# Performance work log

Hardware: AMD Instinct MI355X
Metric: run time of the kernel (lower is better)

## Reference

```python
"""Hybrid decoder layer stack: parallel MoBA block-sparse attention and differential attention branches
merged by per-channel sigmoid gates, a squared-ReLU MLP channel mixer, sandwich RMSNorm around every
sub-layer, and gated per-layer input embeddings.

Inputs:  x (BATCH, SEQ, D_MODEL) float32 residual stream; p (DEPTH, BATCH, SEQ, 256) float32 per-layer inputs;
         per-layer parameters stacked along a leading DEPTH axis.
Output:  (BATCH, SEQ, D_MODEL) residual stream after DEPTH layers.
"""
import math
import jax, jax.numpy as jnp
from jax import lax
import numpy as np

D_MODEL = 2048
BATCH = 2
SEQ = 16384
DEPTH = 1

HEAD_DIM = 128
MOBA_HEADS = D_MODEL // (2 * HEAD_DIM)
MOBA_BLOCK = 256
MOBA_TOPK = 3
MOBA_Q_CHUNK = 64
DIFF_HEADS = D_MODEL // (4 * HEAD_DIM)
DIFF_V_DIM = 2 * HEAD_DIM
DIFF_Q_BLOCK = 128
ROT_DIM = HEAD_DIM // 4
ROPE_THETA = 500000.0
D_FF = 4 * D_MODEL
PLE_DIM = 256
NORM_EPS = 1e-6
MOBA_WIDTH = MOBA_HEADS * HEAD_DIM
DIFF_QK_WIDTH = DIFF_HEADS * 2 * HEAD_DIM
DIFF_V_WIDTH = DIFF_HEADS * DIFF_V_DIM
IN_WIDTH = 3 * MOBA_WIDTH + 2 * DIFF_QK_WIDTH + DIFF_V_WIDTH + 2 * D_MODEL


F32 = jnp.float32


def rmsnorm(x, g):
    xf = x.astype(F32)
    y = xf * lax.rsqrt(jnp.mean(xf * xf, axis=-1, keepdims=True) + NORM_EPS)
    return (y * g.astype(F32)).astype(x.dtype)


def partial_rope(x, pos_f):
    half = ROT_DIM // 2
    inv_freq = 1.0 / (ROPE_THETA ** (jnp.arange(half, dtype=F32) * 2.0 / ROT_DIM))
    ang = pos_f[:, None] * inv_freq[None, :]
    cos, sin = jnp.cos(ang), jnp.sin(ang)
    xf = x.astype(F32)
    x1 = xf[..., :half]
    x2 = xf[..., half:ROT_DIM]
    out = jnp.concatenate([x1 * cos - x2 * sin, x2 * cos + x1 * sin, xf[..., ROT_DIM:]], axis=-1)
    return out.astype(x.dtype)


def moba_attention(q, k, v):
    B, H, S, Dh = q.shape
    nb = -(-S // MOBA_BLOCK)
    topk = min(MOBA_TOPK, nb)
    pad = nb * MOBA_BLOCK - S
    k_p = jnp.pad(k, ((0, 0), (0, 0), (0, pad), (0, 0)))
    v_p = jnp.pad(v, ((0, 0), (0, 0), (0, pad), (0, 0)))
    k_blk = k_p.reshape(B, H, nb, MOBA_BLOCK, Dh)
    v_blk = v_p.reshape(B, H, nb, MOBA_BLOCK, Dh)
    k_mean = jnp.mean(k_blk.astype(F32), axis=3)
    nc = S // MOBA_Q_CHUNK
    q_ch = jnp.moveaxis(q.reshape(B, H, nc, MOBA_Q_CHUNK, Dh), 2, 0)
    bi = jnp.arange(B)[:, None, None, None]
    hi = jnp.arange(H)[None, :, None, None]
    blk_ids = jnp.arange(nb)
    scale = Dh ** -0.5

    def chunk(args):
        ci, qc = args
        q_start = ci * MOBA_Q_CHUNK
        cur = q_start // MOBA_BLOCK
        gate = jnp.einsum('bhqd,bhnd->bhqn', qc.astype(F32), k_mean)
        gate = jnp.where(blk_ids < cur, gate, -jnp.inf)
        _, idx = lax.top_k(gate, topk)
        valid = idx < cur
        k_sel = k_blk[bi, hi, idx]
        v_sel = v_blk[bi, hi, idx]
        s_sel = jnp.einsum('bhqd,bhqjkd->bhqjk', qc, k_sel).astype(F32) * scale
        s_sel = jnp.where(valid[..., None], s_sel, -jnp.inf)
        s_sel = s_sel.reshape(B, H, MOBA_Q_CHUNK, topk * MOBA_BLOCK)
        own0 = cur * MOBA_BLOCK
        k_own = lax.dynamic_slice_in_dim(k_p, own0, MOBA_BLOCK, axis=2)
        v_own = lax.dynamic_slice_in_dim(v_p, own0, MOBA_BLOCK, axis=2)
        s_own = jnp.einsum('bhqd,bhkd->bhqk', qc, k_own).astype(F32) * scale
        q_pos = q_start + jnp.arange(MOBA_Q_CHUNK)
        k_pos = own0 + jnp.arange(MOBA_BLOCK)
        s_own = jnp.where(k_pos[None, :] <= q_pos[:, None], s_own, -jnp.inf)
        probs = jax.nn.softmax(jnp.concatenate([s_sel, s_own], axis=-1), axis=-1).astype(v.dtype)
        p_sel = probs[..., :topk * MOBA_BLOCK].reshape(B, H, MOBA_Q_CHUNK, topk, MOBA_BLOCK)
        p_own = probs[..., topk * MOBA_BLOCK:]
        return (jnp.einsum('bhqjk,bhqjkd->bhqd', p_sel, v_sel)
                + jnp.einsum('bhqk,bhkd->bhqd', p_own, v_own))

    out = lax.map(chunk, (jnp.arange(nc), q_ch))
    return jnp.moveaxis(out, 0, 2).reshape(B, H, S, Dh)


def diff_attention(q, k, v, lam, sub_g, lambda_init):
    B, H, _, S, Dh = q.shape
    nq = S // DIFF_Q_BLOCK
    q_bl = jnp.moveaxis(q.reshape(B, H, 2, nq, DIFF_Q_BLOCK, Dh), 3, 0)
    k_pos = jnp.arange(S)
    scale = Dh ** -0.5

    def block(args):
        bidx, qb = args
        s = jnp.einsum('bhcqd,bhckd->bhcqk', qb, k).astype(F32) * scale
        q_pos = bidx * DIFF_Q_BLOCK + jnp.arange(DIFF_Q_BLOCK)
        s = jnp.where(k_pos[None, :] <= q_pos[:, None], s, -jnp.inf)
        pr = jax.nn.softmax(s, axis=-1)
        attn = (pr[:, :, 0] - lam * pr[:, :, 1]).astype(v.dtype)
        return jnp.einsum('bhqk,bhkd->bhqd', attn, v)

    out = lax.map(block, (jnp.arange(nq), q_bl))
    out = jnp.moveaxis(out, 0, 2).reshape(B, H, S, DIFF_V_DIM)
    return (rmsnorm(out, sub_g) * (1.0 - lambda_init)).astype(v.dtype)


def setup_inputs(seed: int = 0) -> dict:
    key = jax.random.key(seed)
    ks = jax.random.split(key, 24)
    n = lambda k_, shape, s: jax.random.normal(k_, shape, F32) * s
    gain = lambda k_, dim: 1.0 + 0.02 * jax.random.normal(k_, (DEPTH, dim), F32)
    return {
        "x": n(ks[0], (BATCH, SEQ, D_MODEL), 1.0),
        "p": n(ks[1], (DEPTH, BATCH, SEQ, PLE_DIM), 1.0),
        "w_in": n(ks[2], (DEPTH, D_MODEL, IN_WIDTH), D_MODEL ** -0.5),
        "w_br_moba": n(ks[3], (DEPTH, MOBA_WIDTH, D_MODEL), MOBA_WIDTH ** -0.5),
        "w_br_diff": n(ks[4], (DEPTH, DIFF_V_WIDTH, D_MODEL), DIFF_V_WIDTH ** -0.5),
        "w_out": n(ks[5], (DEPTH, D_MODEL, D_MODEL), D_MODEL ** -0.5),
        "lambda_q1": n(ks[6], (DEPTH, HEAD_DIM), 0.1),
        "lambda_k1": n(ks[7], (DEPTH, HEAD_DIM), 0.1),
        "lambda_q2": n(ks[8], (DEPTH, HEAD_DIM), 0.1),
        "lambda_k2": n(ks[9], (DEPTH, HEAD_DIM), 0.1),
        "diff_subln_g": gain(ks[10], DIFF_V_DIM),
        "g_mix_pre": gain(ks[11], D_MODEL),
        "g_mix_post": gain(ks[12], D_MODEL),
        "w_up": n(ks[13], (DEPTH, D_MODEL, D_FF), D_MODEL ** -0.5),
        "w_down": n(ks[14], (DEPTH, D_FF, D_MODEL), D_FF ** -0.5),
        "g_mlp_pre": gain(ks[15], D_MODEL),
        "g_mlp_post": gain(ks[16], D_MODEL),
        "w_ple_proj": n(ks[17], (DEPTH, PLE_DIM, D_MODEL), PLE_DIM ** -0.5),
        "w_ple_gate": n(ks[18], (DEPTH, D_MODEL, D_MODEL), D_MODEL ** -0.5),
        "g_ple_pre": gain(ks[19], D_MODEL),
        "g_ple_post": gain(ks[20], D_MODEL),
    }


def reference(x, p, w_in, w_br_moba, w_br_diff, w_out, lambda_q1, lambda_k1, lambda_q2, lambda_k2,
              diff_subln_g, g_mix_pre, g_mix_post, w_up, w_down, g_mlp_pre, g_mlp_post,
              w_ple_proj, w_ple_gate, g_ple_pre, g_ple_post):
    B, S, _ = x.shape
    pos_f = jnp.arange(S, dtype=F32)
    widths = [MOBA_WIDTH, MOBA_WIDTH, MOBA_WIDTH, DIFF_QK_WIDTH, DIFF_QK_WIDTH, DIFF_V_WIDTH, D_MODEL]
    split_points = [int(v) for v in np.cumsum(widths)]
    h = x
    for i in range(DEPTH):
        lambda_init = 0.8 - 0.6 * math.exp(-0.3 * i)
        u = rmsnorm(h, g_mix_pre[i])
        proj = u @ w_in[i]
        qa, ka, va, qb, kb, vb, ga, gb = jnp.split(proj, split_points, axis=-1)
        to_heads = lambda t: t.reshape(B, S, MOBA_HEADS, HEAD_DIM).transpose(0, 2, 1, 3)
        qa = partial_rope(to_heads(qa), pos_f)
        ka = partial_rope(to_heads(ka), pos_f)
        va = to_heads(va)
        oa = moba_attention(qa, ka, va)
        to_sub = lambda t: t.reshape(B, S, DIFF_HEADS, 2, HEAD_DIM).transpose(0, 2, 3, 1, 4)
        qb = partial_rope(to_sub(qb), pos_f)
        kb = partial_rope(to_sub(kb), pos_f)
        vb = vb.reshape(B, S, DIFF_HEADS, DIFF_V_DIM).transpose(0, 2, 1, 3)
        lam = (jnp.exp(jnp.sum(lambda_q1[i].astype(F32) * lambda_k1[i].astype(F32)))
               - jnp.exp(jnp.sum(lambda_q2[i].astype(F32) * lambda_k2[i].astype(F32)))
               + lambda_init)
        ob = diff_attention(qb, kb, vb, lam, diff_subln_g[i], lambda_init)
        ya = oa.transpose(0, 2, 1, 3).reshape(B, S, MOBA_WIDTH) @ w_br_moba[i]
        yb = ob.transpose(0, 2, 1, 3).reshape(B, S, DIFF_V_WIDTH) @ w_br_diff[i]
        mixed = jax.nn.sigmoid(ga) * ya + jax.nn.sigmoid(gb) * yb
        h = h + rmsnorm(mixed @ w_out[i], g_mix_post[i])
        u2 = rmsnorm(h, g_mlp_pre[i])
        ff = jnp.square(jax.nn.relu(u2 @ w_up[i])) @ w_down[i]
        h = h + rmsnorm(ff, g_mlp_post[i])
        gate = jax.nn.sigmoid(rmsnorm(h, g_ple_pre[i]) @ w_ple_gate[i])
        e = (p[i] @ w_ple_proj[i]) * gate
        h = h + rmsnorm(e, g_ple_post[i])
    return h
```

## Files before the change

kernel.hip:

```cpp
#include <hip/hip_runtime.h>
#include <hip/hip_bf16.h>
#include <cstdio>
#include <cstdint>
#include <cmath>
namespace pg8 {
#define PG8_LAS __attribute__((address_space(3)))
typedef unsigned short bf16_t;
typedef short bf16x8 __attribute__((ext_vector_type(8)));
typedef float f32x4 __attribute__((ext_vector_type(4)));
typedef unsigned u32x4 __attribute__((ext_vector_type(4)));
constexpr int BM = 256, BK = 64, HALF = 128, HTB = HALF * BK * 2  , STAGE_BYTES = 8 * HTB, NXCD = 8, WGM = 8;

__host__ __device__ __forceinline__ int lds_byte(int r, int c) { const int st = (r >> 4) * 2 + (c >> 5), rr = r & 15, cc = c & 31, ob = rr * 64 + cc * 2; return st * 1024 + (ob ^ (((ob >> 9) & 1) << 5)); }
__host__ __device__ __forceinline__ void stage_rc(int b, int& R, int& C) { const int st = b / 1024, sb = b % 1024, swz = sb ^ (((sb >> 9) & 1) << 5); R = (st >> 1) * 16 + swz / 64; C = (st & 1) * 32 + (swz % 64) / 2; }
__host__ __device__ __forceinline__ int perm32(int rho) { const int n = rho >> 4, i = rho & 15; return 8 * (i >> 2) + 4 * n + (i & 3); }

struct Unit { int pm, pn; };
struct Gemm { const bf16_t* A; const bf16_t* Bt; int M, N, K; };

struct StaticOrder {
    int nM, nN, nwg, G, c;
    __host__ __device__ void init(int M, int N, int G_, int c_) { nM = M / BM; nN = N / BM; nwg = nM * nN; G = G_; c = c_; }
    __host__ __device__ bool next(int i, Unit& u) const {
        const long L = (long)i * G + c; if (L >= nwg) return false;
// ... 331 lines not shown
        if ((t) + 1 < NT) { if constexpr (F32) { VMW(); SWRITE_KF(SB); SBAR(); SLOAD_F((const float*)Vh, KBASE((t) + 1)); }  \
                            else { SLOAD_H(Kh, Vh, KBASE((t) + 1)); } SBAR(); }                                               \
        pv_tile<VB, SK>(o, vb0, pa0, pa1, pa2, pa3, ACT((t) - 1)); MASKT(PX0, PX1, (t)); partialSM(PX0, PX1, m_reg, mnX, alX);                                        \
        __syncthreads();                                                                                                      \
        if ((t) + 1 < NT) { VMW(); if constexpr (F32) { SWRITE_VF(SB); SBAR(); if ((t) + 2 < NT) SLOAD_F((const float*)Kh, KBASE((t) + 2)); } \
                            else { SWRITE_H(SB); } }                                                                          \
        RESC(alX); __syncthreads(); } while (0)
    for (int t = 1; t + 1 < NT; t += 2) {
        HALF_STEP(pB0, pB1, mnB, alB, pA0, pA1, alA, t, 1, 0, 0);
        HALF_STEP(pA0, pA1, mnA, alA, pB0, pB1, alB, t + 1, 0, 1, 1);
    }
    const bool even = (NT & 1) == 0;
    if (even) { SBAR(); qkt<1, SK>(pB0, pB1, K_lds, r32, hi, S.qr, ACT(NT - 1)); SBAR(); }
#define QROW(e) (nxt.Q + (size_t)(wid * QBLK + r32) * D + ((e) >> 1) * 16 + hi * 8 + ((e) & 1) * 4)
    if constexpr (F32) { SLOAD_F((const float*)nxt.K, kbn); SBAR();
#pragma unroll
        for (int e = 0; e < 8; ++e) S.tq[e] = *(const f32x4*)QROW(e); }
    else { const size_t qrown_ = (size_t)(wid * QBLK + r32);
        SLOAD_H(nxt.K, nxt.V, kbn); SBAR();
#pragma unroll
        for (int d0 = 0; d0 < 8; ++d0) S.qr[d0] = load8<TIn>(nxt.Q + qrown_ * D + d0 * 16 + hi * 8); }
    SBAR();
    finishSM(pA0, pA1, alA, l_reg, pa0, pa1, pa2, pa3); SBAR();
    if constexpr (F32) {
#pragma unroll
        for (int e = 8; e < 16; ++e) S.tq[e] = *(const f32x4*)QROW(e); SBAR(); }
#undef QROW
    pv_tile<0, SK>(o, vb0, pa0, pa1, pa2, pa3, ACT(even ? NT - 2 : NT - 1));
    if (even) { MASKT(pB0, pB1, NT - 1); partialSM(pB0, pB1, m_reg, mnB, alB); __syncthreads(); RESC(alB);
        finishSM(pB0, pB1, alB, l_reg, pa0, pa1, pa2, pa3); SBAR(); pv_tile<1, SK>(o, vb0, pa0, pa1, pa2, pa3, ACT(NT - 1)); }
    SBAR(); SEAM_K0();
    if (hi == 0) li_l[r32] = l_reg; asm volatile("s_waitcnt lgkmcnt(0)" ::: "memory");
    float rli[16];
#pragma unroll
    for (int r = 0; r < 16; ++r) rli[r] = __builtin_amdgcn_rcpf(li_l[crow(r, hi)]);
    {
    int ld_ = cur.ldo; asm volatile("" : "+s"(ld_));
    TOut* Ow = cur.O + (size_t)(wid * QBLK) * ld_;
#pragma unroll
    for (int r = 0; r < 16; ++r) { const unsigned ro = (unsigned)crow(r, hi) * (unsigned)ld_ + (unsigned)r32;
#pragma unroll
        for (int d0 = 0; d0 < 4; ++d0) { const float v = o[d0][r] * rli[r];
            if constexpr (same_t<TOut, float>::v) { Ow[ro + d0 * 32] = v; }
            else { const float vn = __shfl_xor(v, 1);
                   if ((r32 & 1) == 0) *(unsigned*)(Ow + ro + d0 * 32) = cvtpk(v, vn); } } }
    }
    if constexpr (F32) {
#pragma unroll
        for (int d0 = 0; d0 < 8; ++d0) S.qr[d0] = pack8(S.tq[2 * d0], S.tq[2 * d0 + 1]); }
    __syncthreads();
#undef RESC
#undef KBASE
#undef ACT
#undef MASKT
#undef SEAM_K0
#undef HALF_STEP
}
#undef ROW
#undef VMW
#undef VMWN
#undef SLOAD_H
#undef SWRITE_HK
#undef SWRITE_HV
#undef SWRITE_H
#undef SLOAD_F
#undef SWRITE_KF
#undef SWRITE_VF


template <int KB>
__device__ __forceinline__ void qkt_r(f32x16& p0, f32x16& p1, const char* K_lds, int r32, int hi, const bf16x8* qr) {
    p0 = f32x16{}; p1 = f32x16{};
    const char* kb[4];
#pragma unroll
    for (int dd = 0; dd < 4; ++dd) kb[dd] = K_lds + KB * SHM_K + KSWZ(r32, (dd * 16 + hi * 8) * 2);
#pragma unroll
    for (int d0 = 0; d0 < 8; ++d0) { const char* a = kb[d0 & 3] + (d0 >> 2) * 128;
        bf16x8 b0 = *reinterpret_cast<const bf16x8*>(a);
        bf16x8 b1 = *reinterpret_cast<const bf16x8*>(a + 32 * 256);
        p0 = __builtin_amdgcn_mfma_f32_32x32x16_bf16(b0, qr[d0], p0, 0, 0, 0);
        p1 = __builtin_amdgcn_mfma_f32_32x32x16_bf16(b1, qr[d0], p1, 0, 0, 0); }
}
constexpr int MOBA_LDS_BYTES = 4 * SHM_V + 4 * SHM_K + NW * 64 * 4;
__device__ __forceinline__ void moba_block(const BlockRef<bf16, bf16>& cur, char* lds) {
    const int tid = threadIdx.x, wid = __builtin_amdgcn_readfirstlane(tid >> 6), lane = tid & 63, r32 = lane & 31, hi = lane >> 5;
    char* V_lds = lds; char* K_lds = lds + 4 * SHM_V;
    float* wsc = (float*)(lds + 4 * SHM_V + 4 * SHM_K) + wid * 64; float* li_l = wsc, * al_l = wsc + 32;
    const int sr = tid >> 4, sc = (tid & 15) * 8, vst0 = v_st(sr, sc), vst1 = v_st(32 + sr, sc), kws = KSWZ(sr, sc * 2);
    const int vb0 = (int)(uintptr_t)V_lds + v_rd_base(lane);
    bf16x8 qr[8];
    { const size_t qrow = (size_t)cur.rows[wid * QBLK + r32];
#pragma unroll
      for (int d0 = 0; d0 < 8; ++d0) qr[d0] = load8<bf16>(cur.Q + qrow * D + d0 * 16 + hi * 8); }
    bf16x8 sk0[4], sk1[4], sv0[4], sv1[4];
#pragma unroll
    for (int t = 0; t < 4; ++t) { const bf16* kp = cur.K + (size_t)(t * KVBLK + sr) * D + sc; const bf16* vp = cur.V + (size_t)(t * KVBLK + sr) * D + sc;
        sk0[t] = load8<bf16>(kp); sk1[t] = load8<bf16>(kp + 32 * D); sv0[t] = load8<bf16>(vp); sv1[t] = load8<bf16>(vp + 32 * D); }
    __syncthreads();
#pragma unroll
    for (int t = 0; t < 4; ++t) { *(bf16x8*)(K_lds + t * SHM_K + kws) = sk0[t]; *(bf16x8*)(K_lds + t * SHM_K + kws + 32 * 256) = sk1[t];
        *(bf16x8*)(V_lds + t * SHM_V + vst0) = sv0[t]; *(bf16x8*)(V_lds + t * SHM_V + vst1) = sv1[t]; }
    __syncthreads();
    float m_reg = -1e30f, l_reg = 0; f32x16 o[4] = {};
    const bool causal = cur.P0 == 0; const int qlo = wid * QBLK, qm = qlo + r32 - 4 * hi;
    f32x16 p0, p1; float mn, al; bf16x8 pa0, pa1, pa2, pa3;
#define RESCM(a) do { if (__any((a) < 1.f)) { if (hi == 0) al_l[r32] = (a); asm volatile("s_waitcnt lgkmcnt(0)" ::: "memory");              \
                      for (int d_ = 0; d_ < 4; ++d_) for (int r = 0; r < 16; ++r) o[d_][r] *= al_l[crow(r, hi)]; } } while (0)
#define MT(t) do { SBAR(); qkt_r<t>(p0, p1, K_lds, r32, hi, qr); if (causal && (t) * KVBLK + KVBLK - 1 > qlo) mask_tile(p0, p1, qm - (t) * KVBLK, 1u << 30);   \
        partialSM(p0, p1, m_reg, mn, al); RESCM(al); finishSM(p0, p1, al, l_reg, pa0, pa1, pa2, pa3); SBAR(); pv_tile<t, false>(o, vb0, pa0, pa1, pa2, pa3, true); } while (0)
    MT(0); MT(1); MT(2); MT(3);
#undef MT
#undef RESCM
    if (hi == 0) li_l[r32] = l_reg; asm volatile("s_waitcnt lgkmcnt(0)" ::: "memory");
    float rli[16];
#pragma unroll
    for (int r = 0; r < 16; ++r) rli[r] = __builtin_amdgcn_rcpf(li_l[crow(r, hi)]);
    { const int dme_ = cur.dst[wid * QBLK + r32]; if (hi == 0 && dme_ >= 0) { float2 st_; st_.x = m_reg; st_.y = l_reg; *(float2*)(cur.stat + 2 * (size_t)dme_) = st_; } }
#pragma unroll
    for (int r = 0; r < 16; ++r) { const int di_ = cur.dst[wid * QBLK + crow(r, hi)];
#pragma unroll
        for (int d0 = 0; d0 < 4; ++d0) { const float v = o[d0][r] * rli[r]; const float vn = __shfl_xor(v, 1);
            if ((r32 & 1) == 0 && di_ >= 0) *(unsigned*)(cur.O + (size_t)di_ * 128 + d0 * 32 + r32) = cvtpk(v, vn); } }
}
}
#include <hip/hip_cooperative_groups.h>
namespace cg = cooperative_groups;

constexpr int NWAVES = 8;
#ifndef MK_ONE_LAUNCH
#define MK_ONE_LAUNCH 1
#endif
constexpr int BATCH = 2, SEQ = 16384, T = BATCH * SEQ, DM = 2048, INW = 10240, DFF = 8192, PLE = 256;
constexpr int NH8 = 8;
constexpr float NORM_EPS = 1e-6f;
constexpr float LAMBDA_INIT = 0.2f;
constexpr int NPHASE = 19;

constexpr size_t MiB = 1u << 20;
constexpr size_t WS_ROPE = 1 * MiB;
constexpr size_t WS_KMEAN = 3 * MiB;
constexpr size_t WS_CNT = 0, WS_NBLK = 8192, WS_TAB = 65536;
constexpr size_t WS_BAR = 131072, WS_BAR_BYTES = 16384;
constexpr size_t WS_SEL = 4 * MiB;
constexpr int LSTR = 65536 + SEQ;
constexpr size_t WS_ROWL = 986 * MiB, WS_DSTL = 992 * MiB;
constexpr size_t WS_STATS = 1000 * MiB;
constexpr size_t WS_TOP = 1008 * MiB;
constexpr size_t WS_WIN = 8 * MiB, WS_WA = 48 * MiB, WS_WB = 52 * MiB, WS_WOUT = 56 * MiB, WS_WUP = 64 * MiB, WS_WDN = 96 * MiB, WS_WPG = 128 * MiB, WS_WPP = 136 * MiB;
constexpr size_t WS_PB = 138 * MiB;
constexpr size_t WS_XN = 154 * MiB;
constexpr size_t WS_OB = 154 * MiB;
constexpr size_t WS_QKV = 282 * MiB;
constexpr size_t SEC_ELEMS = (size_t)T * 1024;
constexpr size_t WS_SG = 666 * MiB;
constexpr size_t WS_OA = 922 * MiB;
constexpr size_t WS_MIX = 282 * MiB;
constexpr size_t WS_HID = 282 * MiB;
constexpr size_t WS_G3 = 282 * MiB;
constexpr size_t WS_XN3 = 410 * MiB;
constexpr size_t WS_Y = 794 * MiB;
constexpr size_t WS_END = 986 * MiB;
static_assert(WS_HID + (size_t)T * DFF * 2 <= WS_Y && WS_Y + (size_t)T * DM * 2 <= WS_OA && WS_OA + (size_t)T * 1024 * 2 == WS_END, "ws map");

constexpr int RING_BYTES = 131072, LDS_BYTES = 147456;

#define GAS __attribute__((address_space(1)))
#define LAS __attribute__((address_space(3)))
typedef unsigned short bf16;
typedef unsigned v4u __attribute__((ext_vector_type(4)));
typedef unsigned v2u __attribute__((ext_vector_type(2)));
typedef float f32x4 __attribute__((ext_vector_type(4)));
#define LDS_WAIT() asm volatile("s_waitcnt lgkmcnt(0)" ::: "memory")
__device__ __forceinline__ unsigned f2bf(float f) { unsigned u = __builtin_bit_cast(unsigned, f); return (u + 0x7fffu + ((u >> 16) & 1u)) >> 16; }
__device__ __forceinline__ unsigned pk2(float lo, float hi) { return f2bf(lo) | (f2bf(hi) << 16); }
__device__ __forceinline__ float bflo(unsigned w) { return __uint_as_float(w << 16); }
__device__ __forceinline__ float bfhi(unsigned w) { return __uint_as_float(w & 0xffff0000u); }
__device__ __forceinline__ float wave_sum(float v) {
#pragma unroll
    for (int o = 1; o < 64; o <<= 1) v += __shfl_xor(v, o);
    return v;
}
template <class Tv> __device__ __forceinline__ Tv ntload(const Tv* p) { return __builtin_nontemporal_load(p); }
template <class Tv> __device__ __forceinline__ void ntstore(Tv v, Tv* p) { __builtin_nontemporal_store(v, p); }
__device__ __forceinline__ float sigmoidf_(float x) { return __builtin_amdgcn_rcpf(1.0f + __expf(-x)); }

namespace pg8 {
template <int MODE> struct EpiT {
    static constexpr bool PERM = true, AFTER_DRAIN = false;
    bf16_t* O; int ldo; const bf16_t* G; int ldg;
    __device__ __forceinline__ void operator()(const f32x4 (&acc)[2][2][4][2], const Unit& u, int wr, int wc, int fr, int fq) const {
        const int row0 = u.pm * BM + wr * 64 + fr, col0 = u.pn * BM + wc * 32 + 8 * fq;
#pragma unroll
        for (int ai = 0; ai < 2; ++ai)
#pragma unroll
            for (int m = 0; m < 4; ++m) { const size_t r = (size_t)(row0 + ai * HALF + m * 16);
#pragma unroll
                for (int bj = 0; bj < 2; ++bj) { f32x4 v0 = acc[ai][bj][m][0], v1 = acc[ai][bj][m][1]; const int c = col0 + bj * HALF;
                    if (MODE == 1) {
#pragma unroll
                        for (int e = 0; e < 4; ++e) { float a = fmaxf(v0[e], 0.f), b = fmaxf(v1[e], 0.f); v0[e] = a * a; v1[e] = b * b; } }
                    if (MODE == 2) {
#pragma unroll
                        for (int e = 0; e < 4; ++e) { v0[e] = sigmoidf_(v0[e]); v1[e] = sigmoidf_(v1[e]); } }
                    if (MODE == 3 || MODE == 4) { const u32x4 g = *(const u32x4*)(G + r * ldg + c);
                        v0[0] *= bflo(g.x); v0[1] *= bfhi(g.x); v0[2] *= bflo(g.y); v0[3] *= bfhi(g.y); v1[0] *= bflo(g.z); v1[1] *= bfhi(g.z); v1[2] *= bflo(g.w); v1[3] *= bfhi(g.w); }
                    if (MODE == 4) { const u32x4 g = *(const u32x4*)(O + r * ldo + c);
// ... 328 lines not shown
            const double TWO_PI = 6.283185307179586476925286766559; double q = __builtin_rint(a / TWO_PI); double r = a - q * TWO_PI;
            const double r2 = r * r; double sn = 1.0, cs = 1.0;
            sn = 1.0 - r2 / (22.0 * 23.0); sn = 1.0 - r2 / (20.0 * 21.0) * sn; sn = 1.0 - r2 / (18.0 * 19.0) * sn; sn = 1.0 - r2 / (16.0 * 17.0) * sn; sn = 1.0 - r2 / (14.0 * 15.0) * sn; sn = 1.0 - r2 / (12.0 * 13.0) * sn;
            sn = 1.0 - r2 / (10.0 * 11.0) * sn; sn = 1.0 - r2 / (8.0 * 9.0) * sn; sn = 1.0 - r2 / (6.0 * 7.0) * sn; sn = 1.0 - r2 / (4.0 * 5.0) * sn; sn = 1.0 - r2 / (2.0 * 3.0) * sn; sn = r * sn;
            cs = 1.0 - r2 / (21.0 * 22.0); cs = 1.0 - r2 / (19.0 * 20.0) * cs; cs = 1.0 - r2 / (17.0 * 18.0) * cs; cs = 1.0 - r2 / (15.0 * 16.0) * cs; cs = 1.0 - r2 / (13.0 * 14.0) * cs; cs = 1.0 - r2 / (11.0 * 12.0) * cs;
            cs = 1.0 - r2 / (9.0 * 10.0) * cs; cs = 1.0 - r2 / (7.0 * 8.0) * cs; cs = 1.0 - r2 / (5.0 * 6.0) * cs; cs = 1.0 - r2 / (3.0 * 4.0) * cs; cs = 1.0 - r2 / (1.0 * 2.0) * cs;
            rope[(size_t)pos * 32 + k] = (float)cs; rope[(size_t)pos * 32 + 16 + k] = (float)sn; }
    }
    SEAM(0);
    if (IN(1)) {
        pg8::Gemm g{XN, Win_t, T, INW, DM}; pg8::StaticOrder S; S.init(T, INW, G, bx);
        pg8::EpiInProj E{QKV, SG, (const float*)rope, kmean};
        pg8::gemm_phase<pg8::EpiInProj, pg8::StaticOrder, true, true>(L, g, S, E);
    }
    SEAM(1);
    if (IN(3)) {
        LAS float* km = (LAS float*)L;
        const bf16* QA = QKV;
        for (int u = vcu; u < 16 * 64; u += G) {
            const int bh = u & 15, qb = u >> 4;
            __syncthreads();
            for (int i = tid; i < qb * 128 / 4; i += 512) *(LAS f32x4*)(km + i * 4) = *(const f32x4*)(kmean + (size_t)bh * 64 * 128 + i * 4);
            __syncthreads();
            const int row = tid >> 1, half = tid & 1;
            const bf16* qp = QA + ((size_t)bh * SEQ + (size_t)qb * 256 + row) * 128 + half * 64;
            float q[64];
#pragma unroll
            for (int i = 0; i < 8; ++i) { const v4u w = *(const v4u*)(qp + i * 8);
                q[8 * i + 0] = bflo(w.x); q[8 * i + 1] = bfhi(w.x); q[8 * i + 2] = bflo(w.y); q[8 * i + 3] = bfhi(w.y); q[8 * i + 4] = bflo(w.z); q[8 * i + 5] = bfhi(w.z); q[8 * i + 6] = bflo(w.w); q[8 * i + 7] = bfhi(w.w); }
            float g0 = -__builtin_inff(), g1 = g0, g2 = g0; int i0 = -1, i1 = -1, i2 = -1;
            for (int n = 0; n < qb; ++n) {
                const LAS float* kp = km + n * 128 + half * 64; float s = 0.f;
#pragma unroll
                for (int i = 0; i < 16; ++i) { const f32x4 kv = *(const LAS f32x4*)(kp + 4 * i); s += q[4 * i] * kv.x + q[4 * i + 1] * kv.y + q[4 * i + 2] * kv.z + q[4 * i + 3] * kv.w; }
                s += __shfl_xor(s, 1);
                if (s > g0) { g2 = g1; i2 = i1; g1 = g0; i1 = i0; g0 = s; i0 = n; }
                else if (s > g1) { g2 = g1; i2 = i1; g1 = s; i1 = n; }
                else if (s > g2) { g2 = s; i2 = n; }
            }
            if (half == 0) {
                const int grow = qb * 256 + row; int s0 = -1, s1 = -1, s2 = -1; int* cnt = (int*)(ws + WS_CNT) + bh * 64; float2* stt = (float2*)(ws + WS_STATS);
                float2 none; none.x = -1e30f; none.y = 0.f;
                if (i0 >= 0) s0 = atomicAdd(cnt + i0, 1); else stt[(size_t)(bh * 4 + 0) * SEQ + grow] = none;
                if (i1 >= 0) s1 = atomicAdd(cnt + i1, 1); else stt[(size_t)(bh * 4 + 1) * SEQ + grow] = none;
                if (i2 >= 0) s2 = atomicAdd(cnt + i2, 1); else stt[(size_t)(bh * 4 + 2) * SEQ + grow] = none;
                int4 rec; rec.x = (i0 & 255) | ((i1 & 255) << 8) | ((i2 & 255) << 16); rec.y = s0; rec.z = s1; rec.w = s2;
                ((int4*)(ws + WS_SEL))[(size_t)bh * SEQ + grow] = rec; }
        }
        __syncthreads();
    }
    SEAM(3);
    if (IN(4)) {
        LAS int* cn = (LAS int*)L; LAS int* offs = cn + 64;
        int* ROWL = (int*)(ws + WS_ROWL); int* DSTL = (int*)(ws + WS_DSTL);
        for (int u = vcu; u < 16 * 64; u += G) {
            const int bh = u & 15, chunk = u >> 4;
            __syncthreads();
            if (tid < 64) cn[tid] = ((const int*)(ws + WS_CNT))[bh * 64 + tid];
            __syncthreads();
            if (tid == 0) { int a = 0; for (int j = 0; j < 64; ++j) { offs[j] = a; a += (cn[j] + 255) & ~255; } offs[64] = a; }
            __syncthreads();
            int* rl = ROWL + (size_t)bh * LSTR; int* dl = DSTL + (size_t)bh * LSTR;
            if (tid < 256) { const int row = chunk * 256 + tid; const int4 rec = ((const int4*)(ws + WS_SEL))[(size_t)bh * SEQ + row];
                const int j0 = rec.x & 255, j1 = (rec.x >> 8) & 255, j2 = (rec.x >> 16) & 255;
                if (j0 != 255) { const int gp = offs[j0] + rec.y; rl[gp] = row; dl[gp] = (bh * 4 + 0) * SEQ + row; }
                if (j1 != 255) { const int gp = offs[j1] + rec.z; rl[gp] = row; dl[gp] = (bh * 4 + 1) * SEQ + row; }
                if (j2 != 255) { const int gp = offs[j2] + rec.w; rl[gp] = row; dl[gp] = (bh * 4 + 2) * SEQ + row; }
                rl[65536 + row] = row; dl[65536 + row] = (bh * 4 + 3) * SEQ + row; }
            if (chunk == 0) {
                for (int idx = tid; idx < 64 * 256; idx += 512) { const int j = idx >> 8, c = cn[j], pos = c + (idx & 255);
                    if (pos < ((c + 255) & ~255)) { rl[offs[j] + pos] = 0; dl[offs[j] + pos] = -1; } }
                if (tid == 0) { int k = 0; int2* tab = (int2*)(ws + WS_TAB) + bh * 256;
                    for (int j = 0; j < 64; ++j) { const int nb = (cn[j] + 255) >> 8; for (int b_ = 0; b_ < nb; ++b_) { if (k < 256) { int2 t; t.x = j; t.y = offs[j] + 256 * b_; tab[k] = t; } ++k; } }
                    ((int*)(ws + WS_NBLK))[bh] = k < 256 ? k : 256; }
            }
        }
        __syncthreads();
    }
    SEAM(4);
    if (IN(5)) {
        const int* nblk = (const int*)(ws + WS_NBLK);
        static_assert(swa::MOBA_LDS_BYTES <= LDS_BYTES - 64, "MoBA short-block LDS");
        int Lc = vcu; if (!moba_valid(Lc, nblk)) Lc = moba_next(Lc, G, nblk);
        for (; Lc < MOBA_ITEMS; Lc = moba_next(Lc, G, nblk)) { const ABlock cur = moba_ref(Lc, ws, out); swa::moba_block(cur, (char*)lds); }
        __syncthreads();
    }
    SEAM(5);
    if (IN(6)) {
        const float2* stt = (const float2*)(ws + WS_STATS); const bf16* PART = (const bf16*)out; constexpr float C2 = 1.4426950408889634f * 0.08838834764831845f;
        for (int u0 = gw; u0 < 16 * SEQ; u0 += 4 * NGW) {
            float2 st[4][4]; unsigned pw[4][4];
#pragma unroll
            for (int k = 0; k < 4; ++k) { const int u = u0 + k * NGW, bh = u >> 14, row = u & (SEQ - 1);
#pragma unroll
                for (int s_ = 0; s_ < 4; ++s_) { const size_t di = (size_t)(bh * 4 + s_) * SEQ + row; st[k][s_] = stt[di]; pw[k][s_] = ntload((const unsigned*)(PART + di * 128 + lane * 2)); } }
#pragma unroll
            for (int k = 0; k < 4; ++k) { const int u = u0 + k * NGW, bh = u >> 14, row = u & (SEQ - 1);
                float M = -1e30f;
#pragma unroll
                for (int s_ = 0; s_ < 4; ++s_) if (st[k][s_].y > 0.f) M = fmaxf(M, st[k][s_].x);
                float a0 = 0.f, a1 = 0.f, den = 0.f;
#pragma unroll
                for (int s_ = 0; s_ < 4; ++s_) { const bool ok = st[k][s_].y > 0.f; const float w = ok ? st[k][s_].y * __builtin_amdgcn_exp2f((st[k][s_].x - M) * C2) : 0.f;
                    a0 += ok ? w * bflo(pw[k][s_]) : 0.f; a1 += ok ? w * bfhi(pw[k][s_]) : 0.f; den += w; }
                const float inv = 1.0f / den;
                *(unsigned*)(OAB + ((size_t)(bh >> 3) * SEQ + row) * 2048 + (bh & 7) * 128 + lane * 2) = pk2(a0 * inv, a1 * inv); } }
    }
    SEAM(6);
    if (IN(7)) {
        constexpr int NITEM = 32 * 32;
        int Lc = vcu;
        if (Lc < NITEM) {
            int head = Lc >> 5, xx = Lc & 31, pass = 0;
            ABlock cur = attn_ref(head, xx, ws, out);
            swa::Seam<swa::bf16> S;
            swa::causal_swa_prime<swa::bf16, swa::bf16>(cur, SEQ, (char*)lds, S);
            for (;;) {
                const bool more_pass = pass == 0, more_item = Lc + G < NITEM, last = !more_pass && !more_item;
                int headn = head, xn = xx, passn = pass + 1, Ln = Lc;
                if (!more_pass) { passn = 0; Ln = more_item ? Lc + G : Lc; headn = Ln >> 5; xn = Ln & 31; }
                const int qbn = passn ? 63 - xn : xn;
                ABlock nxt = cur;
                if (!last) nxt = attn_ref(headn, qbn, ws, out);
                swa::causal_swa_block<swa::bf16, swa::bf16>(cur, nxt, SEQ, SEQ, (char*)lds, S);
                if (last) break;
                cur = nxt; head = headn; xx = xn; pass = passn; Lc = Ln;
            }
        }
        __syncthreads();
    }
    SEAM(7);
    if (IN(8)) {
        float lam;
        { const float* q1 = args.in[6]; const float* k1 = args.in[7]; const float* q2 = args.in[8]; const float* k2 = args.in[9];
          const float s1 = wave_sum(q1[lane] * k1[lane] + q1[lane + 64] * k1[lane + 64]), s2 = wave_sum(q2[lane] * k2[lane] + q2[lane + 64] * k2[lane + 64]);
          lam = __expf(s1) - __expf(s2) + LAMBDA_INIT; }
        const bf16* AD = (const bf16*)out; const float* sg = args.in[10];
        const f32x4 gg = *(const f32x4*)(sg + lane * 4);
        for (int u0 = gw; u0 < T * 4; u0 += 4 * NGW) {
            v2u w0[4], w1[4];
#pragma unroll
            for (int k = 0; k < 4; ++k) { const int u = u0 + k * NGW, t = u >> 2, hd = u & 3; const bf16* a = AD + (size_t)t * 4096 + hd * 512 + lane * 4; w0[k] = ntload((const v2u*)a); w1[k] = ntload((const v2u*)(a + 256)); }
#pragma unroll
            for (int k = 0; k < 4; ++k) { const int u = u0 + k * NGW, t = u >> 2, hd = u & 3;
                f32x4 d; d.x = bflo(w0[k].x) - lam * bflo(w1[k].x); d.y = bfhi(w0[k].x) - lam * bfhi(w1[k].x); d.z = bflo(w0[k].y) - lam * bflo(w1[k].y); d.w = bfhi(w0[k].y) - lam * bfhi(w1[k].y);
                const float ss = wave_sum((d.x * d.x + d.y * d.y) + (d.z * d.z + d.w * d.w));
                const float r = (1.0f - LAMBDA_INIT) / sqrtf(ss * (1.f / 256.f) + NORM_EPS);
                v2u o; o.x = pk2(d.x * r * gg.x, d.y * r * gg.y); o.y = pk2(d.z * r * gg.z, d.w * r * gg.w);
                *(v2u*)(OAB + (size_t)t * 2048 + 1024 + hd * 256 + lane * 4) = o; } }
    }
    SEAM(8);
    if (IN(9)) { pg8::Gemm g{OAB, Wa_t, T, DM, 2048}; pg8::StaticOrder S; S.init(T, DM, G, bx); pg8::EpiGate2 E{MIX, SG};
        pg8::gemm_phase<pg8::EpiGate2, pg8::StaticOrder, true, true, true>(L, g, S, E); }
    SEAM(9);
    if (IN(11)) { pg8::Gemm g{MIX, Wout_t, T, DM, DM}; pg8::StaticOrder S; S.init(T, DM, G, bx); pg8::EpiT<0> E{Y, DM, nullptr, 0};
        pg8::gemm_phase<pg8::EpiT<0>, pg8::StaticOrder, true, true>(L, g, S, E); }
    SEAM(11);
    if (IN(12)) row_pass(Y, x_in, args.in[12], out, args.in[15], XN, gw, NGW, lane);
    SEAM(12);
    if (IN(13)) { pg8::Gemm g{XN, Wup_t, T, DFF, DM}; pg8::StaticOrder S; S.init(T, DFF, G, bx); pg8::EpiT<1> E{HID, DFF, nullptr, 0};
        pg8::gemm_phase<pg8::EpiT<1>, pg8::StaticOrder, true, true>(L, g, S, E); }
    SEAM(13);
    if (IN(14)) { pg8::Gemm g{HID, Wdn_t, T, DM, DFF}; pg8::StaticOrder S; S.init(T, DM, G, bx); pg8::EpiT<0> E{Y, DM, nullptr, 0};
        pg8::gemm_phase<pg8::EpiT<0>, pg8::StaticOrder, true, true>(L, g, S, E); }
    SEAM(14);
    if (IN(15)) row_pass(Y, out, args.in[16], out, args.in[19], (bf16*)(ws + WS_XN3), gw, NGW, lane, DM + PLE, p_in);
    SEAM(15);
// ... 58 lines not shown
```

Baseline: 7.779 ms.

## Software-pipeline MoBA block K/V/Q loads across blocks and skip fully masked tiles

Restructures the MoBA attention phase so that global loads for the next work item's Q and first K/V tiles are issued while the current item computes. The second half of the current item's K/V is likewise loaded during the first two tiles. K/V staging is split into two halves held in a persistent register stage struct. It also skips QK/PV tiles that lie entirely above the causal diagonal. This is meant to hide global-memory latency behind MFMA work, at the cost of higher register pressure and extra barriers.

```diff
diff --git a/kernel.hip b/kernel.hip
--- a/kernel.hip
+++ b/kernel.hip
@@ -437,34 +437,46 @@
         p1 = __builtin_amdgcn_mfma_f32_32x32x16_bf16(b1, qr[d0], p1, 0, 0, 0); }
 }
 constexpr int MOBA_LDS_BYTES = 4 * SHM_V + 4 * SHM_K + NW * 64 * 4;
-__device__ __forceinline__ void moba_block(const BlockRef<bf16, bf16>& cur, char* lds) {
+struct MobaStage { bf16x8 qr[8]; bf16x8 k0[2], k1[2], v0[2], v1[2]; };
+#define MOBA_LOAD_Q(B) do { const unsigned qoff_ = (unsigned)(B).rows[wid * QBLK + r32] * D + hi * 8;                                  \
+        _Pragma("unroll") for (int d0 = 0; d0 < 8; ++d0) ST.qr[d0] = load8<bf16>((B).Q + qoff_ + d0 * 16); } while (0)
+#define MOBA_LOAD_KV(B, T0) do { _Pragma("unroll") for (int t = 0; t < 2; ++t) { const unsigned eo_ = (unsigned)(((T0) + t) * KVBLK + sr) * D + sc; \
+        ST.k0[t] = load8<bf16>((B).K + eo_); ST.k1[t] = load8<bf16>((B).K + eo_ + 32 * D); ST.v0[t] = load8<bf16>((B).V + eo_); ST.v1[t] = load8<bf16>((B).V + eo_ + 32 * D); } } while (0)
+#define MOBA_WRITE_KV(T0) do { _Pragma("unroll") for (int t = 0; t < 2; ++t) { *(bf16x8*)(K_lds + ((T0) + t) * SHM_K + kws) = ST.k0[t]; *(bf16x8*)(K_lds + ((T0) + t) * SHM_K + kws + 32 * 256) = ST.k1[t]; \
+        *(bf16x8*)(V_lds + ((T0) + t) * SHM_V + vst0) = ST.v0[t]; *(bf16x8*)(V_lds + ((T0) + t) * SHM_V + vst1) = ST.v1[t]; } } while (0)
+__device__ __forceinline__ void moba_block(const BlockRef<bf16, bf16>& cur, const BlockRef<bf16, bf16>& nxt, bool has_next, char* lds, MobaStage& ST) {
     const int tid = threadIdx.x, wid = __builtin_amdgcn_readfirstlane(tid >> 6), lane = tid & 63, r32 = lane & 31, hi = lane >> 5;
     char* V_lds = lds; char* K_lds = lds + 4 * SHM_V;
     float* wsc = (float*)(lds + 4 * SHM_V + 4 * SHM_K) + wid * 64; float* li_l = wsc, * al_l = wsc + 32;
     const int sr = tid >> 4, sc = (tid & 15) * 8, vst0 = v_st(sr, sc), vst1 = v_st(32 + sr, sc), kws = KSWZ(sr, sc * 2);
     const int vb0 = (int)(uintptr_t)V_lds + v_rd_base(lane);
-    bf16x8 qr[8];
-    { const size_t qrow = (size_t)cur.rows[wid * QBLK + r32];
-#pragma unroll
-      for (int d0 = 0; d0 < 8; ++d0) qr[d0] = load8<bf16>(cur.Q + qrow * D + d0 * 16 + hi * 8); }
-    bf16x8 sk0[4], sk1[4], sv0[4], sv1[4];
-#pragma unroll
-    for (int t = 0; t < 4; ++t) { const bf16* kp = cur.K + (size_t)(t * KVBLK + sr) * D + sc; const bf16* vp = cur.V + (size_t)(t * KVBLK + sr) * D + sc;
-        sk0[t] = load8<bf16>(kp); sk1[t] = load8<bf16>(kp + 32 * D); sv0[t] = load8<bf16>(vp); sv1[t] = load8<bf16>(vp + 32 * D); }
     __syncthreads();
-#pragma unroll
-    for (int t = 0; t < 4; ++t) { *(bf16x8*)(K_lds + t * SHM_K + kws) = sk0[t]; *(bf16x8*)(K_lds + t * SHM_K + kws + 32 * 256) = sk1[t];
-        *(bf16x8*)(V_lds + t * SHM_V + vst0) = sv0[t]; *(bf16x8*)(V_lds + t * SHM_V + vst1) = sv1[t]; }
+    MOBA_WRITE_KV(0);
     __syncthreads();
+    MOBA_LOAD_KV(cur, 2);
+    SBAR();
     float m_reg = -1e30f, l_reg = 0; f32x16 o[4] = {};
     const bool causal = cur.P0 == 0; const int qlo = wid * QBLK, qm = qlo + r32 - 4 * hi;
     f32x16 p0, p1; float mn, al; bf16x8 pa0, pa1, pa2, pa3;
 #define RESCM(a) do { if (__any((a) < 1.f)) { if (hi == 0) al_l[r32] = (a); asm volatile("s_waitcnt lgkmcnt(0)" ::: "memory");              \
                       for (int d_ = 0; d_ < 4; ++d_) for (int r = 0; r < 16; ++r) o[d_][r] *= al_l[crow(r, hi)]; } } while (0)
-#define MT(t) do { SBAR(); qkt_r<t>(p0, p1, K_lds, r32, hi, qr); if (causal && (t) * KVBLK + KVBLK - 1 > qlo) mask_tile(p0, p1, qm - (t) * KVBLK, 1u << 30);   \
-        partialSM(p0, p1, m_reg, mn, al); RESCM(al); finishSM(p0, p1, al, l_reg, pa0, pa1, pa2, pa3); SBAR(); pv_tile<t, false>(o, vb0, pa0, pa1, pa2, pa3, true); } while (0)
-    MT(0); MT(1); MT(2); MT(3);
-#undef MT
+#define SKIPT(t) (causal && (t) * KVBLK > qlo + QBLK - 1)
+#define MTA(t) do { if (!SKIPT(t)) { SBAR(); qkt_r<t>(p0, p1, K_lds, r32, hi, ST.qr); if (causal && (t) * KVBLK + KVBLK - 1 > qlo) mask_tile(p0, p1, qm - (t) * KVBLK, 1u << 30); } } while (0)
+#define MTB(t) do { if (!SKIPT(t)) { partialSM(p0, p1, m_reg, mn, al); RESCM(al); finishSM(p0, p1, al, l_reg, pa0, pa1, pa2, pa3); SBAR(); pv_tile<t, false>(o, vb0, pa0, pa1, pa2, pa3, true); } } while (0)
+    MTA(0); MTB(0); MTA(1); MTB(1);
+    SBAR();
+    MOBA_WRITE_KV(2);
+    __syncthreads();
+    if (has_next) MOBA_LOAD_KV(nxt, 0);
+    SBAR();
+    MTA(2); MTB(2); MTA(3);
+    SBAR();
+    if (has_next) MOBA_LOAD_Q(nxt);
+    SBAR();
+    MTB(3);
+#undef MTA
+#undef MTB
+#undef SKIPT
 #undef RESCM
     if (hi == 0) li_l[r32] = l_reg; asm volatile("s_waitcnt lgkmcnt(0)" ::: "memory");
     float rli[16];
@@ -477,6 +489,14 @@
         for (int d0 = 0; d0 < 4; ++d0) { const float v = o[d0][r] * rli[r]; const float vn = __shfl_xor(v, 1);
             if ((r32 & 1) == 0 && di_ >= 0) *(unsigned*)(cur.O + (size_t)di_ * 128 + d0 * 32 + r32) = cvtpk(v, vn); } }
 }
+__device__ __forceinline__ void moba_prime(const BlockRef<bf16, bf16>& cur, MobaStage& ST) {
+    const int tid = threadIdx.x, wid = __builtin_amdgcn_readfirstlane(tid >> 6), lane = tid & 63, r32 = lane & 31, hi = lane >> 5;
+    const int sr = tid >> 4, sc = (tid & 15) * 8;
+    MOBA_LOAD_Q(cur); MOBA_LOAD_KV(cur, 0);
+}
+#undef MOBA_LOAD_Q
+#undef MOBA_LOAD_KV
+#undef MOBA_WRITE_KV
 }
 #include <hip/hip_cooperative_groups.h>
 namespace cg = cooperative_groups;
@@ -971,7 +991,14 @@
         const int* nblk = (const int*)(ws + WS_NBLK);
         static_assert(swa::MOBA_LDS_BYTES <= LDS_BYTES - 64, "MoBA short-block LDS");
         int Lc = vcu; if (!moba_valid(Lc, nblk)) Lc = moba_next(Lc, G, nblk);
-        for (; Lc < MOBA_ITEMS; Lc = moba_next(Lc, G, nblk)) { const ABlock cur = moba_ref(Lc, ws, out); swa::moba_block(cur, (char*)lds); }
+        if (Lc < MOBA_ITEMS) {
+            ABlock cur = moba_ref(Lc, ws, out); swa::MobaStage ST; swa::moba_prime(cur, ST);
+            for (;;) { const int Ln = moba_next(Lc, G, nblk); const bool has_next = Ln < MOBA_ITEMS;
+                ABlock nxt = cur; if (has_next) nxt = moba_ref(Ln, ws, out);
+                swa::moba_block(cur, nxt, has_next, (char*)lds, ST);
+                if (!has_next) break;
+                cur = nxt; Lc = Ln; }
+        }
         __syncthreads();
     }
     SEAM(5);
```

Result: no change. 7.722 ms (-0.7%).
